# Performance work log

Measured on AMD Instinct MI355X. Metric: run time of the kernel, lower is better.

## Reference

```python
"""Hybrid streaming-encoder trunk: 4 post-norm (DeepNorm) residual layers over a shared
residual stream, interleaving two chunk-causal token mixers.

  layer i uses mixer (i mod 2):
    0 -> A: chunked softmax attention with a learned clipped relative-position bias
            (each frame reads its own 64-frame chunk and the previous 8 chunks)
    1 -> B: forgetting attention (FoX): softmax logits + sum_{s<j<=t} log f_j,
            per-frame causal, swept in 128-query blocks
  Each mixer branch is widened Mamba-block style: its single input projection
  yields q | k | v | z, and the attention output is multiplied by SiLU(z)
  before the output projection. There is no separate channel mixer.
  x <- LayerNorm(alpha * x + mixer(x)),  alpha = (2*DEPTH)^(1/4).

Inputs:  x (BATCH, SEQ, D_MODEL) float32 plus per-layer parameters.
Output:  (BATCH, SEQ, D_MODEL).
"""
import math
import jax, jax.numpy as jnp
from jax import lax

D_MODEL = 1024
BATCH = 8
SEQ = 8192
DEPTH = 4

CHUNK = 64
N_PAST_CHUNKS = 8
N_MIXERS = 2
N_HEADS = 16
HEAD_DIM = 64
MIX_WIDTH = N_HEADS * HEAD_DIM
MAX_REL = 128
Q_BLOCK = 128
N_A_LAYERS = (DEPTH + N_MIXERS - 1) // N_MIXERS
N_B_LAYERS = DEPTH // N_MIXERS
LN_EPS = 1e-5
NEG_INF = -1e30
DEEPNORM_ALPHA = (2.0 * DEPTH) ** 0.25
DEEPNORM_BETA = (8.0 * DEPTH) ** -0.25


def layer_norm(x, g, b):
    xf = x.astype(jnp.float32)
    mu = jnp.mean(xf, axis=-1, keepdims=True)
    var = jnp.mean(jnp.square(xf - mu), axis=-1, keepdims=True)
    y = (xf - mu) * lax.rsqrt(var + LN_EPS) * g.astype(jnp.float32) + b.astype(jnp.float32)
    return y.astype(x.dtype)


def split_heads(t):
    b, s, _ = t.shape
    return t.reshape(b, s, N_HEADS, HEAD_DIM).transpose(0, 2, 1, 3)


def merge_heads(t):
    b, h, s, d = t.shape
    return t.transpose(0, 2, 1, 3).reshape(b, s, h * d)


def chunk_relpos_attention(q, k, v, rel_bias):
    """q,k,v: (B,H,S,dh); rel_bias: (H, 2*MAX_REL+1). Each chunk attends to the
    gathered band of its own chunk plus the N_PAST_CHUNKS previous chunks."""
    b, h, s, d = q.shape
    n_chunks = s // CHUNK
    pad = N_PAST_CHUNKS * CHUNK
    band = (N_PAST_CHUNKS + 1) * CHUNK
    kp = jnp.pad(k, ((0, 0), (0, 0), (pad, 0), (0, 0)))
    vp = jnp.pad(v, ((0, 0), (0, 0), (pad, 0), (0, 0)))
    qi = jnp.arange(CHUNK)[:, None]
    kj = jnp.arange(band)[None, :]
    rel_idx = jnp.clip(qi - kj + pad, -MAX_REL, MAX_REL) + MAX_REL
    bias = rel_bias.astype(jnp.float32)[:, rel_idx]
    scale = 1.0 / math.sqrt(d)

    def one_chunk(c):
        start = c * CHUNK
        qc = lax.dynamic_slice_in_dim(q, start, CHUNK, axis=2)
        kc = lax.dynamic_slice_in_dim(kp, start, band, axis=2)
        vc = lax.dynamic_slice_in_dim(vp, start, band, axis=2)
        logits = jnp.einsum('bhqd,bhkd->bhqk', qc, kc).astype(jnp.float32) * scale + bias
        valid = (start - pad + jnp.arange(band)) >= 0
        logits = jnp.where(valid[None, None, None, :], logits, NEG_INF)
        p = jax.nn.softmax(logits, axis=-1).astype(v.dtype)
        return jnp.einsum('bhqk,bhkd->bhqd', p, vc)

    out = lax.map(one_chunk, jnp.arange(n_chunks))
    return out.transpose(1, 2, 0, 3, 4).reshape(b, h, s, d)


def forgetting_attention(q, k, v, log_f):
    """q,k,v: (B,H,S,dh); log_f: (B,H,S) float32 log forget gates.
    logit[t,s] = q_t.k_s/sqrt(dh) + F[t] - F[s], F = cumsum(log f), s <= t."""
    b, h, s, d = q.shape
    n_blocks = s // Q_BLOCK
    cum_f = jnp.cumsum(log_f, axis=-1)
    q_blocks = q.reshape(b, h, n_blocks, Q_BLOCK, d).transpose(2, 0, 1, 3, 4)
    f_blocks = cum_f.reshape(b, h, n_blocks, Q_BLOCK).transpose(2, 0, 1, 3)
    kpos = jnp.arange(s)
    scale = 1.0 / math.sqrt(d)

    def one_block(args):
        qb, fb, blk = args
        qpos = blk * Q_BLOCK + jnp.arange(Q_BLOCK)
        logits = jnp.einsum('bhqd,bhkd->bhqk', qb, k).astype(jnp.float32) * scale
        logits = logits + fb[..., :, None] - cum_f[..., None, :]
        mask = kpos[None, :] <= qpos[:, None]
        logits = jnp.where(mask[None, None], logits, NEG_INF)
        p = jax.nn.softmax(logits, axis=-1).astype(v.dtype)
        return jnp.einsum('bhqk,bhkd->bhqd', p, v)

    out = lax.map(one_block, (q_blocks, f_blocks, jnp.arange(n_blocks)))
    return out.transpose(1, 2, 0, 3, 4).reshape(b, h, s, d)


def mixer_a(x, w_in, rel_bias, w_out):
    h = x @ w_in
    q, k, v, z = jnp.split(h, 4, axis=-1)
    o = merge_heads(chunk_relpos_attention(split_heads(q), split_heads(k), split_heads(v), rel_bias))
    return (o * jax.nn.silu(z)) @ w_out


def mixer_b(x, w_in, w_f, b_f, w_out):
    h = x @ w_in
    q, k, v, z = jnp.split(h, 4, axis=-1)
    log_f = jax.nn.log_sigmoid((x @ w_f + b_f).astype(jnp.float32))
    log_f = log_f.transpose(0, 2, 1)
    o = merge_heads(forgetting_attention(split_heads(q), split_heads(k), split_heads(v), log_f))
    return (o * jax.nn.silu(z)) @ w_out


def _in_proj(key, n):
    w = jax.random.normal(key, (n, D_MODEL, 4 * MIX_WIDTH), jnp.float32) * D_MODEL ** -0.5
    col_scale = jnp.concatenate([
        jnp.ones((2 * MIX_WIDTH,), jnp.float32),
        jnp.full((MIX_WIDTH,), DEEPNORM_BETA, jnp.float32),
        jnp.ones((MIX_WIDTH,), jnp.float32)])
    return w * col_scale


def _out_proj(key, n):
    return jax.random.normal(key, (n, MIX_WIDTH, D_MODEL), jnp.float32) * (MIX_WIDTH ** -0.5) * DEEPNORM_BETA


def setup_inputs(seed: int = 0) -> dict:
    key = jax.random.key(seed)
    ks = jax.random.split(key, 10)
    x = jax.random.normal(ks[0], (BATCH, SEQ, D_MODEL), jnp.float32)
    w_in_a = _in_proj(ks[1], N_A_LAYERS)
    rel_bias_a = jax.random.normal(ks[2], (N_A_LAYERS, N_HEADS, 2 * MAX_REL + 1), jnp.float32) * 0.1
    w_out_a = _out_proj(ks[3], N_A_LAYERS)
    w_in_b = _in_proj(ks[4], N_B_LAYERS)
    w_f_b = jax.random.normal(ks[5], (N_B_LAYERS, D_MODEL, N_HEADS), jnp.float32) * D_MODEL ** -0.5
    b_f_b = 2.0 + 0.5 * jax.random.normal(ks[6], (N_B_LAYERS, N_HEADS), jnp.float32)
    w_out_b = _out_proj(ks[7], N_B_LAYERS)
    ln_g = 1.0 + 0.05 * jax.random.normal(ks[8], (DEPTH, D_MODEL), jnp.float32)
    ln_b = 0.02 * jax.random.normal(ks[9], (DEPTH, D_MODEL), jnp.float32)
    return {"x": x, "w_in_a": w_in_a, "rel_bias_a": rel_bias_a, "w_out_a": w_out_a,
            "w_in_b": w_in_b, "w_f_b": w_f_b, "b_f_b": b_f_b, "w_out_b": w_out_b,
            "ln_g": ln_g, "ln_b": ln_b}


def reference(x, w_in_a, rel_bias_a, w_out_a, w_in_b, w_f_b, b_f_b, w_out_b, ln_g, ln_b):
    for i in range(DEPTH):
        j = i // N_MIXERS
        if i % N_MIXERS == 0:
            y = mixer_a(x, w_in_a[j], rel_bias_a[j], w_out_a[j])
        else:
            y = mixer_b(x, w_in_b[j], w_f_b[j], b_f_b[j], w_out_b[j])
        x = layer_norm(DEEPNORM_ALPHA * x + y, ln_g[i], ln_b[i])
    return x
```

## Files before the change

### kernel.hip

```cpp
#include <hip/hip_runtime.h>
#include <hip/hip_cooperative_groups.h>
#include <cstdio>
#include <cstdint>
namespace cg = cooperative_groups;

typedef unsigned short bf16_t;
typedef short bf16x8 __attribute__((ext_vector_type(8)));
typedef float f32x4 __attribute__((ext_vector_type(4)));
typedef float f32x16 __attribute__((ext_vector_type(16)));
typedef unsigned u32x4 __attribute__((ext_vector_type(4)));
typedef unsigned u32x2 __attribute__((ext_vector_type(2)));

constexpr int DM = 1024, NB = 8, SEQ = 8192, MTOK = NB * SEQ, NH = 16, DEPTH = 4;
constexpr float LN_EPS = 1e-5f;
constexpr float ALPHA = 1.681792830507429f;
constexpr float LOG2E = 1.4426950408889634f;
constexpr int LDS_BYTES = 131072;

constexpr size_t WS_XB = 0;
constexpr size_t WS_QKVZ = WS_XB + (size_t)MTOK * 1024 * 2;
constexpr size_t WS_VT = WS_QKVZ + (size_t)MTOK * 4096 * 2;
constexpr size_t WS_G = WS_VT + (size_t)MTOK * 1024 * 2;
constexpr size_t WS_WIN = WS_G + (size_t)MTOK * 1024 * 2;
constexpr size_t WS_WOUT = WS_WIN + (size_t)DEPTH * 4096 * 1024 * 2;
constexpr size_t WS_F = WS_WOUT + (size_t)DEPTH * 1024 * 1024 * 2;
constexpr size_t WS_NRM = WS_F + (size_t)NB * NH * SEQ * 4;
constexpr size_t WS_CTR = WS_NRM + (size_t)2 * 1024 * 128 * 4;
constexpr size_t WS_END = WS_CTR + 256;

extern __shared__ __attribute__((aligned(16))) unsigned char g_shm[];

struct Params {
    const float* x; const float* w_in_a; const float* rel_bias_a; const float* w_out_a;
    const float* w_in_b; const float* w_f_b; const float* b_f_b; const float* w_out_b;
    const float* ln_g; const float* ln_b;
    float* out; unsigned char* ws;
};

typedef __bf16 bf16x2_t __attribute__((ext_vector_type(2)));
typedef float f32x2_t __attribute__((ext_vector_type(2)));
__device__ __forceinline__ unsigned cvt_pk_bf16(float lo, float hi) { const f32x2_t v = {lo, hi}; const bf16x2_t r = __builtin_convertvector(v, bf16x2_t); return __builtin_bit_cast(unsigned, r); }
__device__ __forceinline__ float ld_coh(const float* p) { return __hip_atomic_load(p, __ATOMIC_RELAXED, __HIP_MEMORY_SCOPE_AGENT); }
template <int CTRL> __device__ __forceinline__ float dpp_f(float v) { return __int_as_float(__builtin_amdgcn_update_dpp(0, __float_as_int(v), CTRL, 0xf, 0xf, false)); }
__device__ __forceinline__ float bf_lo(unsigned u) { return __uint_as_float(u << 16); }
__device__ __forceinline__ float bf_hi(unsigned u) { return __uint_as_float(u & 0xffff0000u); }

#define LAS __attribute__((address_space(3)))
constexpr int BK = 64, HALF = 128, HTB = HALF * BK * 2, GK = 1024;
__device__ __forceinline__ int lds_byte(int r, int c) { const int st = (r >> 4) * 2 + (c >> 5), rr = r & 15, cc = c & 31, ob = rr * 64 + cc * 2; return st * 1024 + (ob ^ (((ob >> 9) & 1) << 5)); }
__device__ __forceinline__ void stage_rc(int b, int& R, int& C) { const int st = b / 1024, sb = b % 1024, swz = sb ^ (((sb >> 9) & 1) << 5); R = (st >> 1) * 16 + swz / 64; C = (st & 1) * 32 + (swz % 64) / 2; }
__device__ __forceinline__ int perm32(int rho) { const int n = rho >> 4, i = rho & 15; return 8 * (i >> 2) + 4 * n + (i & 3); }

__device__ __forceinline__ void tile_map(int L, int nM, int nN, int& pm, int& pn) {
    const int nwg = nM * nN; int wgid = L;
    { const int q = nwg / 8, r = nwg % 8, xcd = wgid % 8, off = wgid / 8; wgid = (xcd < r ? xcd * (q + 1) : r * (q + 1) + (xcd - r) * q) + off; }
    const int nig = 8 * nN, gid = wgid / nig, fm = gid * 8, gsz = (nM - fm) < 8 ? (nM - fm) : 8;
    pm = fm + ((wgid % nig) % gsz); pn = (wgid % nig) / gsz;
}

struct Unit { int pm, pn; };
constexpr size_t TSTEP = (size_t)256 * GK * 2;
struct Sched {
    int mode;
    const char* XB; const char* W; int G, c;
    __device__ __forceinline__ bool next(int i, Unit& u) const {
        const long L = (long)i * G + c; if (L >= (mode == 0 ? 4096 : 1024)) return false;
        tile_map((int)L, 256, mode == 0 ? 16 : 4, u.pm, u.pn); return true;
    }
    __device__ __forceinline__ bool vt(const Unit& u) const { return mode == 0 && u.pn >= 8 && u.pn < 12; }
    __device__ __forceinline__ const char* pA(const Unit& u) const { return vt(u) ? W + (size_t)u.pn * TSTEP : XB + (size_t)u.pm * TSTEP; }
    __device__ __forceinline__ const char* pB(const Unit& u) const { return vt(u) ? XB + (size_t)u.pm * TSTEP : W + (size_t)u.pn * TSTEP; }
};
struct Epi {
    int mode; bf16_t* QKVZ; bf16_t* VT; const float* xin; float* of; float* nrm;
    __device__ __forceinline__ void operator()(const f32x4 (&acc)[2][2][4][2], const Unit& u, int wr, int wc, int fr, int fq) const {
        if (mode == 0) {
            bf16_t* ob; long ldo;
            if (u.pn >= 8 && u.pn < 12) { ob = VT + ((long)((u.pm >> 5) * 1024 + (u.pn - 8) * 256)) * SEQ + (u.pm & 31) * 256; ldo = SEQ; }
            else { ob = QKVZ + (long)u.pm * 256 * 4096 + u.pn * 256; ldo = 4096; }
            if (nrm && u.pn < 8) {
                const int which = u.pn >> 2, pnl = u.pn & 3;
#pragma unroll
                for (int ai = 0; ai < 2; ++ai)
#pragma unroll
                    for (int bj = 0; bj < 2; ++bj) {
                        float mx = 0.f;
#pragma unroll
                        for (int m = 0; m < 4; ++m) {
                            const f32x4 v0 = acc[ai][bj][m][0], v1 = acc[ai][bj][m][1];
                            float s = (v0[0] * v0[0] + v0[1] * v0[1]) + (v0[2] * v0[2] + v0[3] * v0[3]) + (v1[0] * v1[0] + v1[1] * v1[1]) + (v1[2] * v1[2] + v1[3] * v1[3]);
                            s += __shfl_xor(s, 16); s += __shfl_xor(s, 32);
                            mx = fmaxf(mx, s);
                        }
                        mx = fmaxf(mx, dpp_f<0xB1>(mx)); mx = fmaxf(mx, dpp_f<0x4E>(mx)); mx = fmaxf(mx, dpp_f<0x141>(mx)); mx = fmaxf(mx, dpp_f<0x140>(mx));
                        if (fr == 0 && fq == 0) nrm[((long)which * 1024 + (u.pm * 4 + 2 * ai + wr)) * 32 + pnl * 8 + 4 * bj + wc] = mx * 1.02f;
                    }
            }
#pragma unroll
            for (int ai = 0; ai < 2; ++ai)
#pragma unroll
                for (int m = 0; m < 4; ++m) {
                    bf16_t* rp = ob + (long)(ai * HALF + wr * 64 + m * 16 + fr) * ldo + wc * 32 + fq * 8;
#pragma unroll
                    for (int bj = 0; bj < 2; ++bj) {
                        const f32x4 v0 = acc[ai][bj][m][0], v1 = acc[ai][bj][m][1];
                        u32x4 w; w.x = cvt_pk_bf16(v0[0], v0[1]); w.y = cvt_pk_bf16(v0[2], v0[3]); w.z = cvt_pk_bf16(v1[0], v1[1]); w.w = cvt_pk_bf16(v1[2], v1[3]);
                        *(u32x4*)(rp + bj * HALF) = w;
                    }
                }
        } else {
            const long o = (long)u.pm * 256 * 1024 + u.pn * 256;
#pragma unroll
            for (int ai = 0; ai < 2; ++ai)
#pragma unroll
                for (int m = 0; m < 4; ++m) {
                    const long ro = o + (long)(ai * HALF + wr * 64 + m * 16 + fr) * 1024 + wc * 32 + fq * 8;
#pragma unroll
                    for (int bj = 0; bj < 2; ++bj)
#pragma unroll
                        for (int n = 0; n < 2; ++n) {
                            const f32x4 xv = *(const f32x4*)(xin + ro + bj * HALF + n * 4);
                            const f32x4 r = xv * ALPHA + acc[ai][bj][m][n];
                            *(f32x4*)(of + ro + bj * HALF + n * 4) = r;
                        }
                }
        }
    }
};

__device__ __forceinline__ void gemm_phase(LAS unsigned char* lds, const Sched& S, const Epi& E) {
    int tid = threadIdx.x; asm volatile("" : "+v"(tid));
    const int wid = __builtin_amdgcn_readfirstlane(tid >> 6), lane = tid & 63, wr = wid >> 2, wc = wid & 3, fr = lane & 15, fq = lane >> 4;
    constexpr int K = GK, nt = K / BK;
    unsigned voffA[2], voffB[2];
#pragma unroll
    for (int i = 0; i < 2; ++i) { int R, C; stage_rc(tid * 16 + i * 8192, R, C); const int Rb = (R & ~31) + perm32(R & 31);
        voffA[i] = (unsigned)(R * K + C) * 2u; voffB[i] = (unsigned)(Rb * K + C) * 2u; }
    constexpr size_t kstep = (size_t)(BK * 2);
    constexpr size_t hstep = (size_t)HALF * K * 2;
    const unsigned ldsw = (unsigned)wid * 1024u;
    const int aoff = lds_byte(wr * 64 + fr, fq * 8), boff = lds_byte(wc * 32 + fr, fq * 8);
#define PG8_SA(b, h) (((b) * 2 + (h)) * HTB)
#define PG8_SB(b, h) ((4 + (b) * 2 + (h)) * HTB)
#define PG8_STAGE(bufoff, gbase, voff) do { _Pragma("unroll") for (int _i = 0; _i < 2; ++_i) \
        __builtin_amdgcn_global_load_lds((const unsigned*)((const char*)(gbase) + (voff)[_i]), (LAS unsigned*)(lds + (bufoff) + ldsw + _i * 8192), 16, 0, 0); } while (0)
#define PG8_LDA(dst, b, h) do { _Pragma("unroll") for (int m = 0; m < 4; ++m) _Pragma("unroll") for (int k = 0; k < 2; ++k) dst[m][k] = *(const LAS bf16x8*)(lds + PG8_SA(b, h) + aoff + m * 2048 + k * 1024); } while (0)
#define PG8_LDB(dst, b, h) do { _Pragma("unroll") for (int n = 0; n < 2; ++n) _Pragma("unroll") for (int k = 0; k < 2; ++k) dst[n][k] = *(const LAS bf16x8*)(lds + PG8_SB(b, h) + boff + n * 2048 + k * 1024); } while (0)
#define PG8_MMA(ai, bj, At, Bt) do { __builtin_amdgcn_s_setprio(1); _Pragma("unroll") for (int m = 0; m < 4; ++m) _Pragma("unroll") for (int n = 0; n < 2; ++n) _Pragma("unroll") for (int k = 0; k < 2; ++k) \
        acc[ai][bj][m][n] = __builtin_amdgcn_mfma_f32_16x16x32_bf16(Bt[n][k], At[m][k], acc[ai][bj][m][n], 0, 0, 0); __builtin_amdgcn_s_setprio(0); } while (0)
#define PG8_WAIT_V(n) asm volatile("s_waitcnt vmcnt(" #n ")" ::: "memory")
#define PG8_WAIT_L(n) asm volatile("s_waitcnt lgkmcnt(" #n ")" ::: "memory")
#define PG8_BAR __builtin_amdgcn_s_barrier()
#define PG8_SCHED __builtin_amdgcn_sched_barrier(0)
    Unit cur, nxt; int ui = 0;
    if (!S.next(0, cur)) return;
    f32x4 acc[2][2][4][2];
#pragma unroll
    for (int a = 0; a < 2; ++a)
#pragma unroll
        for (int b = 0; b < 2; ++b)
#pragma unroll
            for (int m = 0; m < 4; ++m)
#pragma unroll
                for (int n = 0; n < 2; ++n) acc[a][b][m][n] = (f32x4){0.f, 0.f, 0.f, 0.f};
    bf16x8 At[4][2], B0[2][2], B1[2][2];
    const char* cA = S.pA(cur); const char* cB = S.pB(cur);
    PG8_STAGE(PG8_SB(0, 0), cB, voffB); PG8_STAGE(PG8_SB(0, 1), cB + hstep, voffB); PG8_STAGE(PG8_SA(0, 0), cA, voffA); PG8_STAGE(PG8_SA(0, 1), cA + hstep, voffA);
    if (wr == 1) PG8_BAR;
    PG8_WAIT_V(2); PG8_BAR;
    PG8_STAGE(PG8_SB(1, 0), cB + kstep, voffB); PG8_STAGE(PG8_SA(1, 0), cA + kstep, voffA); PG8_STAGE(PG8_SB(1, 1), cB + hstep + kstep, voffB);
    PG8_WAIT_V(6); PG8_BAR;
    for (;;) {
        const bool has_next = S.next(ui + 1, nxt);
        const char* nA = has_next ? S.pA(nxt) : cA; const char* nB = has_next ? S.pB(nxt) : cB;
        for (int t = 0; t < nt; t += 2) {
            const bool last = (t == nt - 2);
            const char* a1 = cA + (size_t)(t + 1) * kstep;
            const char* a2 = last ? nA : cA + (size_t)(t + 2) * kstep; const char* b2 = last ? nB : cB + (size_t)(t + 2) * kstep;
            const char* a3 = a2 + kstep; const char* b3 = b2 + kstep;
            PG8_LDB(B0, 0, 0); PG8_LDB(B1, 0, 1); PG8_SCHED; PG8_LDA(At, 0, 0); PG8_STAGE(PG8_SA(1, 1), a1 + hstep, voffA);
            PG8_WAIT_V(8); PG8_WAIT_L(0); PG8_BAR; PG8_MMA(0, 0, At, B0); PG8_MMA(0, 1, At, B1); PG8_BAR; PG8_SCHED;
            PG8_LDA(At, 0, 1); PG8_STAGE(PG8_SB(0, 0), b2, voffB); PG8_STAGE(PG8_SB(0, 1), b2 + hstep, voffB); PG8_STAGE(PG8_SA(0, 0), a2, voffA);
            PG8_WAIT_V(8); PG8_WAIT_L(0); PG8_BAR; PG8_MMA(1, 0, At, B0); PG8_MMA(1, 1, At, B1); PG8_BAR; PG8_SCHED;
            PG8_LDB(B0, 1, 0); PG8_LDB(B1, 1, 1); PG8_SCHED; PG8_LDA(At, 1, 0); PG8_STAGE(PG8_SA(0, 1), a2 + hstep, voffA);
            PG8_WAIT_V(8); PG8_WAIT_L(0); PG8_BAR; PG8_MMA(0, 0, At, B0); PG8_MMA(0, 1, At, B1); PG8_BAR; PG8_SCHED;
            PG8_LDA(At, 1, 1); PG8_STAGE(PG8_SB(1, 0), b3, voffB); PG8_STAGE(PG8_SB(1, 1), b3 + hstep, voffB); PG8_STAGE(PG8_SA(1, 0), a3, voffA);
            PG8_WAIT_V(8); PG8_WAIT_L(0); PG8_BAR; PG8_MMA(1, 0, At, B0); PG8_MMA(1, 1, At, B1); PG8_BAR; PG8_SCHED;
        }
        if (wr == 0) PG8_BAR;
        E(acc, cur, wr, wc, fr, fq);
        if (!has_next) break;
#pragma unroll
        for (int a = 0; a < 2; ++a)
#pragma unroll
            for (int b = 0; b < 2; ++b)
#pragma unroll
                for (int m = 0; m < 4; ++m)
#pragma unroll
                    for (int n = 0; n < 2; ++n) acc[a][b][m][n] = (f32x4){0.f, 0.f, 0.f, 0.f};
        cur = nxt; cA = nA; cB = nB; ++ui;
        if (wr == 1) PG8_BAR;
    }
    PG8_WAIT_V(0);
    PG8_BAR;
#undef PG8_SA
#undef PG8_SB
#undef PG8_STAGE
#undef PG8_LDA
#undef PG8_LDB
#undef PG8_MMA
}

constexpr int KROW = 144, VROW = 136;
constexpr int L_KB = 0, L_VB = 2 * 64 * KROW, L_FB = L_VB + 2 * 64 * VROW, L_RELB = L_FB + 512, L_OST = L_RELB + 1280, L_UW = L_OST + 8 * 32 * KROW, L_ATT_END = L_UW + 8 * 128 * 4;
static_assert(L_ATT_END <= LDS_BYTES, "lds");
constexpr float TH_DEFER = 8.0f;
constexpr float PRUNE_NAT = 60.0f;

template <int MODE>
__device__ __forceinline__ void attn_unit(const bf16_t* __restrict__ QKVZ, const bf16_t* __restrict__ VT, const float* __restrict__ aux,
                                          bf16_t* __restrict__ G, int b, int h, int qb, int jlo, const float* __restrict__ nrm) {
    unsigned char* lds = g_shm;
    int tid = threadIdx.x; asm volatile("" : "+v"(tid));
    const int w = tid >> 6, lane = tid & 63, q = lane & 31, hh = lane >> 5;
    const int r0 = qb * 256 + w * 32, t = r0 + q;
    const int jhi = qb * 4 + 3, cw = qb * 4 + (w >> 1);
    const int lrow = tid >> 3, lch = tid & 7;
    const bf16_t* kbase = QKVZ + ((long)(b * SEQ + lrow)) * 4096 + 1024 + h * 64 + lch * 8;
    const bf16_t* vbase = VT + ((long)((b * NH + h) * 64 + lrow)) * SEQ + lch * 8;
    const float* fbase = aux + (long)(b * NH + h) * SEQ;
    constexpr float SC = 0.125f * LOG2E;

    __syncthreads();
    bf16x8 qf[4];
    {
        const bf16_t* qp = QKVZ + ((long)(b * SEQ + t)) * 4096 + h * 64 + hh * 8;
#pragma unroll
        for (int ks = 0; ks < 4; ++ks) qf[ks] = *(const bf16x8*)(qp + ks * 16);
    }
    float Ft = 0.f;
    if (MODE == 1) Ft = fbase[t] * LOG2E;
    u32x4 k0r, v0r, k1r, v1r, k2r, v2r; float f0r = 0.f, f1r = 0.f, f2r = 0.f;
    k0r = *(const u32x4*)(kbase + (long)jhi * 64 * 4096);       v0r = *(const u32x4*)(vbase + jhi * 64);
    k1r = *(const u32x4*)(kbase + (long)(jhi - 1) * 64 * 4096); v1r = *(const u32x4*)(vbase + (jhi - 1) * 64);
    k2r = *(const u32x4*)(kbase + (long)(jhi - 2) * 64 * 4096); v2r = *(const u32x4*)(vbase + (jhi - 2) * 64);
    if (MODE == 1) { if (tid < 64) { f0r = fbase[jhi * 64 + tid]; f1r = fbase[(jhi - 1) * 64 + tid]; f2r = fbase[(jhi - 2) * 64 + tid]; } }
    u32x4 zpre[4];
#pragma unroll
    for (int i = 0; i < 4; ++i) zpre[i] = *(const u32x4*)(QKVZ + (long)(b * SEQ + r0 + (lane >> 3) + 8 * i) * 4096 + 3072 + h * 64 + (lane & 7) * 8);
    if (MODE == 1) {
        int* JL = (int*)(lds + L_RELB);
        const float* NQ = nrm + ((long)(b * 128)) * 32 + 2 * h;
        const float* NK = nrm + ((long)(1024 + b * 128)) * 32 + 2 * h;
        float Qa = 0.f, Qb = 0.f, Bd = 0.f;
#pragma unroll
        for (int i = 0; i < 4; ++i) { Qa = fmaxf(Qa, sqrtf(ld_coh(NQ + (4 * qb + i) * 32))); Qb = fmaxf(Qb, sqrtf(ld_coh(NQ + (4 * qb + i) * 32 + 1))); }
#pragma unroll
        for (int i = 0; i < 4; ++i) Bd = fmaxf(Bd, Qa * sqrtf(ld_coh(NK + (4 * qb + i) * 32)) + Qb * sqrtf(ld_coh(NK + (4 * qb + i) * 32 + 1)));
        if (tid == 0) *JL = 4 * qb;
        __syncthreads();
        if (tid < 4 * qb) {
            const float Bj = Qa * sqrtf(ld_coh(NK + tid * 32)) + Qb * sqrtf(ld_coh(NK + tid * 32 + 1));
            const float Dj = ld_coh(fbase + 256 * qb) - ld_coh(fbase + 64 * tid + 63);
            if (!((Bj + Bd) * 0.125f + Dj < -PRUNE_NAT)) atomicMin(JL, tid);
        }
        __syncthreads();
        jlo = *JL;
        float* UW = (float*)(lds + L_UW) + w * 128;
        const float qa = sqrtf(ld_coh(NQ + cw * 32)), qbb = sqrtf(ld_coh(NQ + cw * 32 + 1));
        const float Fr0 = ld_coh(fbase + r0);
        for (int jr = lane; jr < cw - jlo; jr += 64) {
            const int j = jlo + jr;
            const float ka = sqrtf(ld_coh(NK + j * 32)), kb = sqrtf(ld_coh(NK + j * 32 + 1));
            UW[jr] = (qa * ka + qbb * kb) * SC + (Fr0 - ld_coh(fbase + 64 * j + 63)) * LOG2E;
        }
    }
    if (MODE == 0) { if (tid < 257) ((float*)(lds + L_RELB))[tid] = aux[h * 257 + tid] * LOG2E; }

    f32x16 O0, O1;
#pragma unroll
    for (int i = 0; i < 16; ++i) { O0[i] = 0.f; O1[i] = 0.f; }
    float m_run = 0.f, l_run = 0.f, m_min = -1e30f;
    bool first = true;

    auto LOADT = [&](u32x4& kr, u32x4& vr, float& fr_, int jj) __attribute__((always_inline)) {
        if (jj >= jlo) {
            kr = *(const u32x4*)(kbase + (long)jj * 64 * 4096);
            vr = *(const u32x4*)(vbase + jj * 64);
            if (MODE == 1) { if (tid < 64) fr_ = fbase[jj * 64 + tid]; }
        }
    };
    auto STEP = [&](u32x4& kreg, u32x4& vreg, float& freg, int j) __attribute__((always_inline)) {
        const int buf = (jhi - j) & 1;
        unsigned char* KB = lds + L_KB + buf * 64 * KROW;
        unsigned char* VB = lds + L_VB + buf * 64 * VROW;
        float* FB = (float*)(lds + L_FB + buf * 256);
        *(u32x4*)(KB + lrow * KROW + lch * 16) = kreg;
        *(u32x2*)(VB + lrow * VROW + lch * 16) = (u32x2){vreg.x, vreg.y};
        *(u32x2*)(VB + lrow * VROW + lch * 16 + 8) = (u32x2){vreg.z, vreg.w};
        if (MODE == 1) { if (tid < 64) FB[tid] = freg * LOG2E; }
        __syncthreads();
        LOADT(kreg, vreg, freg, j - 3);
        bool active;
        if (MODE == 0) active = (j >= cw - 8 && j <= cw);
        else {
            active = (j <= cw);
            if (j < cw) { const float ub = ((const float*)(lds + L_UW))[w * 128 + (j - jlo)]; if (ub - m_min < -PRUNE_NAT * LOG2E) active = false; }
        }
        if (active) {
            f32x16 s0, s1;
#pragma unroll
            for (int i = 0; i < 16; ++i) { s0[i] = 0.f; s1[i] = 0.f; }
#pragma unroll
            for (int ks = 0; ks < 4; ++ks) {
                const bf16x8 k0 = *(const bf16x8*)(KB + q * KROW + (16 * ks + 8 * hh) * 2);
                const bf16x8 k1 = *(const bf16x8*)(KB + (32 + q) * KROW + (16 * ks + 8 * hh) * 2);
                s0 = __builtin_amdgcn_mfma_f32_32x32x16_bf16(k0, qf[ks], s0, 0, 0, 0);
                s1 = __builtin_amdgcn_mfma_f32_32x32x16_bf16(k1, qf[ks], s1, 0, 0, 0);
            }
            if (MODE == 0) {
                const float* RB = (const float*)(lds + L_RELB);
                if (r0 - (64 * j + 63) >= 128) {
                    const float cb = RB[256] - m_run;
#pragma unroll
                    for (int i = 0; i < 16; ++i) { s0[i] = s0[i] * SC + cb; s1[i] = s1[i] * SC + cb; }
                } else {
#pragma unroll
                    for (int i = 0; i < 16; ++i) {
                        const int kl = (i & 3) + 8 * (i >> 2) + 4 * hh;
                        int rel0 = t - (64 * j + kl), rel1 = rel0 - 32;
                        rel0 = rel0 < -128 ? -128 : (rel0 > 128 ? 128 : rel0);
                        rel1 = rel1 < -128 ? -128 : (rel1 > 128 ? 128 : rel1);
                        s0[i] = s0[i] * SC + (RB[rel0 + 128] - m_run);
                        s1[i] = s1[i] * SC + (RB[rel1 + 128] - m_run);
                    }
                }
            } else {
                const bool diag = (j == cw);
                const float base = Ft - m_run;
#pragma unroll
                for (int g = 0; g < 4; ++g) {
                    const f32x4 f0 = *(const f32x4*)(FB + 8 * g + 4 * hh);
                    const f32x4 f1 = *(const f32x4*)(FB + 32 + 8 * g + 4 * hh);
#pragma unroll
                    for (int e = 0; e < 4; ++e) {
                        const int i = 4 * g + e;
                        float x0 = s0[i] * SC + (base - f0[e]);
                        float x1 = s1[i] * SC + (base - f1[e]);
                        if (diag) {
                            const int sp = 64 * j + 8 * g + 4 * hh + e;
                            if (sp > t) x0 = -1e30f;
                            if (sp + 32 > t) x1 = -1e30f;
                        }
                        s0[i] = x0; s1[i] = x1;
                    }
                }
            }
            float mx = s0[0];
#pragma unroll
            for (int i = 1; i < 16; ++i) mx = fmaxf(mx, s0[i]);
#pragma unroll
            for (int i = 0; i < 16; ++i) mx = fmaxf(mx, s1[i]);
            if (first || __any(mx > TH_DEFER)) {
                mx = fmaxf(mx, __shfl_xor(mx, 32));
                float d;
                if (first) { d = mx; }
                else {
                    d = fmaxf(mx, 0.f);
                    const float al = __builtin_amdgcn_exp2f(-d);
                    l_run *= al;
#pragma unroll
                    for (int i = 0; i < 16; ++i) { O0[i] *= al; O1[i] *= al; }
                }
                m_run += d;
#pragma unroll
                for (int i = 0; i < 16; ++i) { s0[i] -= d; s1[i] -= d; }
                first = false;
                if (MODE == 1) {
                    float mm = m_run;
#pragma unroll
                    for (int o = 32; o >= 1; o >>= 1) mm = fminf(mm, __shfl_xor(mm, o));
                    m_min = mm;
                }
            }
            float ps = 0.f;
#pragma unroll
            for (int i = 0; i < 16; ++i) { s0[i] = __builtin_amdgcn_exp2f(s0[i]); s1[i] = __builtin_amdgcn_exp2f(s1[i]); ps += s0[i] + s1[i]; }
            l_run += ps;
#pragma unroll
            for (int s = 0; s < 4; ++s) {
                u32x4 pw;
                if (s < 2) { pw.x = cvt_pk_bf16(s0[8 * s + 0], s0[8 * s + 1]); pw.y = cvt_pk_bf16(s0[8 * s + 2], s0[8 * s + 3]); pw.z = cvt_pk_bf16(s0[8 * s + 4], s0[8 * s + 5]); pw.w = cvt_pk_bf16(s0[8 * s + 6], s0[8 * s + 7]); }
                else { const int sp = s - 2; pw.x = cvt_pk_bf16(s1[8 * sp + 0], s1[8 * sp + 1]); pw.y = cvt_pk_bf16(s1[8 * sp + 2], s1[8 * sp + 3]); pw.z = cvt_pk_bf16(s1[8 * sp + 4], s1[8 * sp + 5]); pw.w = cvt_pk_bf16(s1[8 * sp + 6], s1[8 * sp + 7]); }
                const bf16x8 pf = __builtin_bit_cast(bf16x8, pw);
                {
                    const u32x2 lo = *(const u32x2*)(VB + q * VROW + (16 * s + 4 * hh) * 2);
                    const u32x2 hi = *(const u32x2*)(VB + q * VROW + (16 * s + 8 + 4 * hh) * 2);
                    const bf16x8 vf = __builtin_bit_cast(bf16x8, ((u32x4){lo.x, lo.y, hi.x, hi.y}));
                    O0 = __builtin_amdgcn_mfma_f32_32x32x16_bf16(vf, pf, O0, 0, 0, 0);
                }
                {
                    const u32x2 lo = *(const u32x2*)(VB + (32 + q) * VROW + (16 * s + 4 * hh) * 2);
                    const u32x2 hi = *(const u32x2*)(VB + (32 + q) * VROW + (16 * s + 8 + 4 * hh) * 2);
                    const bf16x8 vf = __builtin_bit_cast(bf16x8, ((u32x4){lo.x, lo.y, hi.x, hi.y}));
                    O1 = __builtin_amdgcn_mfma_f32_32x32x16_bf16(vf, pf, O1, 0, 0, 0);
                }
            }
        }
    };
    for (int j = jhi; j >= jlo; j -= 3) {
        STEP(k0r, v0r, f0r, j);
        if (j - 1 >= jlo) STEP(k1r, v1r, f1r, j - 1);
        if (j - 2 >= jlo) STEP(k2r, v2r, f2r, j - 2);
    }
    const float lt = l_run + __shfl_xor(l_run, 32);
    const float inv = 1.0f / lt;
    unsigned char* OST = lds + L_OST + w * 32 * KROW;
#pragma unroll
    for (int g = 0; g < 4; ++g) {
        u32x2 w0, w1;
        w0.x = cvt_pk_bf16(O0[4 * g + 0] * inv, O0[4 * g + 1] * inv); w0.y = cvt_pk_bf16(O0[4 * g + 2] * inv, O0[4 * g + 3] * inv);
        w1.x = cvt_pk_bf16(O1[4 * g + 0] * inv, O1[4 * g + 1] * inv); w1.y = cvt_pk_bf16(O1[4 * g + 2] * inv, O1[4 * g + 3] * inv);
        *(u32x2*)(OST + q * KROW + (8 * g + 4 * hh) * 2) = w0;
        *(u32x2*)(OST + q * KROW + (32 + 8 * g + 4 * hh) * 2) = w1;
    }
    __syncthreads();
#pragma unroll
    for (int i = 0; i < 4; ++i) {
        const int row = (lane >> 3) + 8 * i, ch = lane & 7;
        const u32x4 o8 = *(const u32x4*)(OST + row * KROW + ch * 16);
        const long tok = (long)(b * SEQ + r0 + row);
        const u32x4 z8 = zpre[i];
        u32x4 r8;
#pragma unroll
        for (int e = 0; e < 4; ++e) {
            const unsigned ou = o8[e], zu = z8[e];
            const float z0 = bf_lo(zu), z1 = bf_hi(zu);
            const float g0 = bf_lo(ou) * z0 / (1.0f + __expf(-z0));
            const float g1 = bf_hi(ou) * z1 / (1.0f + __expf(-z1));
            r8[e] = cvt_pk_bf16(g0, g1);
        }
        *(u32x4*)(G + tok * 1024 + h * 64 + ch * 8) = r8;
    }
}

__device__ __forceinline__ void transpose_w(const float* __restrict__ src, int N, bf16_t* __restrict__ dst, int tile) {
    float* T = (float*)g_shm;
    int tid = threadIdx.x; asm volatile("" : "+v"(tid));
    const int ntn = N / 64, kt = tile / ntn, ntl = tile % ntn, k0 = kt * 64, n0 = ntl * 64;
    __syncthreads();
#pragma unroll
    for (int e = 0; e < 8; ++e) { const int idx = tid + 512 * e, kk = idx >> 6, nn = idx & 63; T[kk * 65 + nn] = src[(long)(k0 + kk) * N + n0 + nn]; }
    __syncthreads();
#pragma unroll
    for (int e = 0; e < 4; ++e) { const int idx = tid + 512 * e, nn = idx >> 5, kp = idx & 31;
        *(unsigned*)(dst + (long)(n0 + nn) * 1024 + k0 + 2 * kp) = cvt_pk_bf16(T[(2 * kp) * 65 + nn], T[(2 * kp + 1) * 65 + nn]); }
}

__device__ __forceinline__ float log_sigmoid(float z) { return fminf(z, 0.f) - log1pf(expf(-fabsf(z))); }

__device__ __forceinline__ void ln_phase(float* __restrict__ io, bf16_t* __restrict__ XB, const float* __restrict__ g, const float* __restrict__ bta,
                                         const float* __restrict__ wf, const float* __restrict__ bf, float* __restrict__ LOGF) {
    int tid = threadIdx.x; asm volatile("" : "+v"(tid));
    const int w = tid >> 6, lane = tid & 63;
    f32x4* WF = (f32x4*)g_shm;
    if (wf) {
        __syncthreads();
        for (int idx = tid; idx < 4096; idx += 512) {
            const int ln = idx & 63, hq = (idx >> 6) & 3, ie = idx >> 8, k = 4 * (ln + 64 * (ie >> 2)) + (ie & 3);
            WF[idx] = *(const f32x4*)(wf + k * 16 + 4 * hq);
        }
        __syncthreads();
    }
    f32x4 gv[4], bv[4];
#pragma unroll
    for (int i = 0; i < 4; ++i) { gv[i] = *(const f32x4*)(g + 4 * (lane + 64 * i)); bv[i] = *(const f32x4*)(bta + 4 * (lane + 64 * i)); }
    const int rstride = gridDim.x * 8;
    f32x4 nv[4];
    {
        const int row = blockIdx.x * 8 + w;
        if (row < MTOK) {
#pragma unroll
            for (int i = 0; i < 4; ++i) nv[i] = *(const f32x4*)(io + (long)row * 1024 + 4 * (lane + 64 * i));
        }
    }
    for (int row = blockIdx.x * 8 + w; row < MTOK; row += rstride) {
        float* rp = io + (long)row * 1024;
        f32x4 v[4];
#pragma unroll
        for (int i = 0; i < 4; ++i) v[i] = nv[i];
        if (row + rstride < MTOK) {
#pragma unroll
            for (int i = 0; i < 4; ++i) nv[i] = *(const f32x4*)(io + (long)(row + rstride) * 1024 + 4 * (lane + 64 * i));
        }
        float s = 0.f;
#pragma unroll
        for (int i = 0; i < 4; ++i) s += (v[i][0] + v[i][1]) + (v[i][2] + v[i][3]);
#pragma unroll
        for (int o = 32; o >= 1; o >>= 1) s += __shfl_xor(s, o);
        const float mu = s * (1.0f / 1024.0f);
        float qs = 0.f;
#pragma unroll
        for (int i = 0; i < 4; ++i) { v[i] = v[i] - mu; qs += (v[i][0] * v[i][0] + v[i][1] * v[i][1]) + (v[i][2] * v[i][2] + v[i][3] * v[i][3]); }
#pragma unroll
        for (int o = 32; o >= 1; o >>= 1) qs += __shfl_xor(qs, o);
        const float rstd = 1.0f / sqrtf(qs * (1.0f / 1024.0f) + LN_EPS);
#pragma unroll
        for (int i = 0; i < 4; ++i) {
            v[i] = v[i] * rstd * gv[i] + bv[i];
            *(f32x4*)(rp + 4 * (lane + 64 * i)) = v[i];
            u32x2 pk; pk.x = cvt_pk_bf16(v[i][0], v[i][1]); pk.y = cvt_pk_bf16(v[i][2], v[i][3]);
            *(u32x2*)(XB + (long)row * 1024 + 4 * (lane + 64 * i)) = pk;
        }
        if (wf) {
            float a[16];
#pragma unroll
            for (int c = 0; c < 16; ++c) a[c] = 0.f;
#pragma unroll
            for (int i = 0; i < 4; ++i)
#pragma unroll
                for (int e = 0; e < 4; ++e) {
                    const float xv = v[i][e];
#pragma unroll
                    for (int hq = 0; hq < 4; ++hq) {
                        const f32x4 w4 = WF[((i * 4 + e) * 4 + hq) * 64 + lane];
                        a[4 * hq + 0] += xv * w4[0]; a[4 * hq + 1] += xv * w4[1]; a[4 * hq + 2] += xv * w4[2]; a[4 * hq + 3] += xv * w4[3];
                    }
                }
#pragma unroll
            for (int i = 0; i < 8; ++i) { const bool up = (lane & 32) != 0; const float send = up ? a[i] : a[i + 8], keep = up ? a[i + 8] : a[i]; a[i] = keep + __shfl_xor(send, 32); }
#pragma unroll
            for (int i = 0; i < 4; ++i) { const bool up = (lane & 16) != 0; const float send = up ? a[i] : a[i + 4], keep = up ? a[i + 4] : a[i]; a[i] = keep + __shfl_xor(send, 16); }
#pragma unroll
            for (int i = 0; i < 2; ++i) { const bool up = (lane & 8) != 0; const float send = up ? a[i] : a[i + 2], keep = up ? a[i + 2] : a[i]; a[i] = keep + __shfl_xor(send, 8); }
            { const bool up = (lane & 4) != 0; const float send = up ? a[0] : a[1], keep = up ? a[1] : a[0]; a[0] = keep + __shfl_xor(send, 4); }
            a[0] += __shfl_xor(a[0], 2); a[0] += __shfl_xor(a[0], 1);
            if ((lane & 3) == 0) {
                const int hd = ((lane >> 5) & 1) * 8 + ((lane >> 4) & 1) * 4 + ((lane >> 3) & 1) * 2 + ((lane >> 2) & 1);
                const int bb = row / SEQ, ss = row % SEQ;
                LOGF[((long)(bb * NH + hd)) * SEQ + ss] = log_sigmoid(a[0] + bf[hd]);
            }
        }
    }
}

__device__ __forceinline__ void scan_phase(float* __restrict__ F) {
    float* red = (float*)g_shm;
    int tid = threadIdx.x; asm volatile("" : "+v"(tid));
    const int w = tid >> 6, lane = tid & 63;
    for (int bh = blockIdx.x; bh < NB * NH; bh += gridDim.x) {
        float* p = F + (long)bh * SEQ + tid * 16;
        f32x4 v[4];
#pragma unroll
        for (int i = 0; i < 4; ++i) v[i] = *(const f32x4*)(p + 4 * i);
        float run = 0.f;
#pragma unroll
        for (int i = 0; i < 4; ++i)
#pragma unroll
            for (int e = 0; e < 4; ++e) { run += v[i][e]; v[i][e] = run; }
        float inc = run;
#pragma unroll
        for (int o = 1; o < 64; o <<= 1) { const float y = __shfl_up(inc, o); if (lane >= o) inc += y; }
        __syncthreads();
        if (lane == 63) red[w] = inc;
        __syncthreads();
        float base = inc - run;
        for (int ww = 0; ww < w; ++ww) base += red[ww];
#pragma unroll
        for (int i = 0; i < 4; ++i) { v[i] = v[i] + base; *(f32x4*)(p + 4 * i) = v[i]; }
    }
}

__device__ __forceinline__ void grid_bar(unsigned* ctr, unsigned target) {
    __syncthreads();
    if (threadIdx.x == 0) {
        __builtin_amdgcn_fence(__ATOMIC_RELEASE, "agent");
        __hip_atomic_fetch_add(ctr, 1u, __ATOMIC_RELAXED, __HIP_MEMORY_SCOPE_AGENT);
        while (__hip_atomic_load(ctr, __ATOMIC_RELAXED, __HIP_MEMORY_SCOPE_AGENT) < target) __builtin_amdgcn_s_sleep(4);
        __builtin_amdgcn_fence(__ATOMIC_ACQUIRE, "agent");
    }
    __syncthreads();
}

__global__ void __launch_bounds__(512, 2) fwd_megakernel(Params p) {
    cg::grid_group grid = cg::this_grid();
    bf16_t* XB = (bf16_t*)(p.ws + WS_XB);
    bf16_t* QKVZ = (bf16_t*)(p.ws + WS_QKVZ);
    bf16_t* VT = (bf16_t*)(p.ws + WS_VT);
    bf16_t* G = (bf16_t*)(p.ws + WS_G);
    bf16_t* WIN = (bf16_t*)(p.ws + WS_WIN);
    bf16_t* WOUT = (bf16_t*)(p.ws + WS_WOUT);
    float* F = (float*)(p.ws + WS_F);
    float* NRM = (float*)(p.ws + WS_NRM);
    unsigned* CTR = (unsigned*)(p.ws + WS_CTR);
    unsigned bar_gen = 0;
#define GRID_BAR() do { ++bar_gen; grid_bar(CTR, bar_gen * gridDim.x); } while (0)
    const int tid = threadIdx.x;
    LAS unsigned char* lds = (LAS unsigned char*)g_shm;

    {
        const long nvec = (long)MTOK * 1024 / 8;
#pragma unroll 4
        for (long i = (long)blockIdx.x * 512 + tid; i < nvec; i += (long)gridDim.x * 512) {
            const f32x4 a = *(const f32x4*)(p.x + i * 8), c = *(const f32x4*)(p.x + i * 8 + 4);
            u32x4 o; o.x = cvt_pk_bf16(a[0], a[1]); o.y = cvt_pk_bf16(a[2], a[3]); o.z = cvt_pk_bf16(c[0], c[1]); o.w = cvt_pk_bf16(c[2], c[3]);
            *(u32x4*)(XB + i * 8) = o;
        }
        for (int u = blockIdx.x; u < DEPTH * 1280; u += gridDim.x) {
            const int l = u / 1280, tl = u % 1280;
            if (tl < 1024) {
                const float* src = ((l & 1) ? p.w_in_b : p.w_in_a) + (long)(l >> 1) * 1024 * 4096;
                transpose_w(src, 4096, WIN + (long)l * 4096 * 1024, tl);
            } else {
                const float* src = ((l & 1) ? p.w_out_b : p.w_out_a) + (long)(l >> 1) * 1024 * 1024;
                transpose_w(src, 1024, WOUT + (long)l * 1024 * 1024, tl - 1024);
            }
        }
    }
    grid.sync();

#pragma unroll 1
    for (int layer = 0; layer < DEPTH; ++layer) {
        const bool isB = (layer & 1) != 0;
        const bf16_t* Wi = WIN + (long)layer * 4096 * 1024;
        const bf16_t* Wo = WOUT + (long)layer * 1024 * 1024;
        if (isB) scan_phase(F);
        {
            Sched S; S.mode = 0; S.XB = (const char*)XB; S.W = (const char*)Wi; S.G = gridDim.x; S.c = blockIdx.x;
            Epi E; E.mode = 0; E.QKVZ = QKVZ; E.VT = VT; E.xin = nullptr; E.of = nullptr; E.nrm = isB ? NRM : nullptr;
            __syncthreads();
            gemm_phase(lds, S, E);
        }
        GRID_BAR();
        for (int u = blockIdx.x; u < 4096; u += gridDim.x) {
            const int c = u & 255, i = u >> 8, bh = i * 8 + (c & 7);
            int qb = c >> 3;
            if (isB && (i & 1)) qb = 31 - qb;
            const int b = bh >> 4, h = bh & 15;
            if (!isB) attn_unit<0>(QKVZ, VT, p.rel_bias_a + (long)(layer >> 1) * NH * 257, G, b, h, qb, (qb * 4 - 8) > 0 ? (qb * 4 - 8) : 0, nullptr);
            else attn_unit<1>(QKVZ, VT, F, G, b, h, qb, 0, NRM);
        }
        GRID_BAR();
        {
            Sched S; S.mode = 1; S.XB = (const char*)G; S.W = (const char*)Wo; S.G = gridDim.x; S.c = blockIdx.x;
            Epi E; E.mode = 1; E.QKVZ = nullptr; E.VT = nullptr; E.xin = (layer == 0) ? p.x : p.out; E.of = p.out; E.nrm = nullptr;
            __syncthreads();
            gemm_phase(lds, S, E);
        }
        GRID_BAR();
        {
            const bool nextB = (layer + 1 < DEPTH) && ((layer + 1) & 1);
            const int jn = (layer + 1) >> 1;
            ln_phase(p.out, XB, p.ln_g + layer * 1024, p.ln_b + layer * 1024,
                     nextB ? p.w_f_b + (long)jn * 1024 * 16 : nullptr, nextB ? p.b_f_b + jn * 16 : nullptr, F);
        }
        if (layer + 1 < DEPTH) GRID_BAR();
    }
}

extern "C" void kernel_launch(void* const* d_in, const int* in_sizes, int n_in, void* d_out, int out_size, void* d_ws, size_t ws_size, hipStream_t stream) {
    static int grid_blocks = 0;
    if (grid_blocks == 0) {
        if (ws_size < WS_END) { fprintf(stderr, "kernel_launch: workspace too small (%zu < %zu)\n", ws_size, (size_t)WS_END); grid_blocks = -1; return; }
        int dev = 0, cus = 0, per_cu = 0;
        hipGetDevice(&dev);
        hipDeviceGetAttribute(&cus, hipDeviceAttributeMultiprocessorCount, dev);
        hipFuncSetAttribute((const void*)fwd_megakernel, hipFuncAttributeMaxDynamicSharedMemorySize, LDS_BYTES);
        hipOccupancyMaxActiveBlocksPerMultiprocessor(&per_cu, (const void*)fwd_megakernel, 512, LDS_BYTES);
        if (per_cu < 1) { fprintf(stderr, "kernel_launch: occupancy query says %d blocks per CU\n", per_cu); per_cu = 1; }
        grid_blocks = cus * 1;
        (void)hipGetLastError();
    }
    if (grid_blocks < 0) return;
    if (hipMemsetAsync((char*)d_ws + WS_CTR, 0, 256, stream) != hipSuccess) { fprintf(stderr, "kernel_launch: memset of the barrier counter failed\n"); return; }
    Params p{};
    p.x = (const float*)d_in[0]; p.w_in_a = (const float*)d_in[1]; p.rel_bias_a = (const float*)d_in[2]; p.w_out_a = (const float*)d_in[3];
    p.w_in_b = (const float*)d_in[4]; p.w_f_b = (const float*)d_in[5]; p.b_f_b = (const float*)d_in[6]; p.w_out_b = (const float*)d_in[7];
    p.ln_g = (const float*)d_in[8]; p.ln_b = (const float*)d_in[9];
    p.out = (float*)d_out; p.ws = (unsigned char*)d_ws;
    void* args[] = {&p};
    hipError_t e = hipLaunchCooperativeKernel((const void*)fwd_megakernel, dim3(grid_blocks), dim3(512), args, LDS_BYTES, stream);
    if (e != hipSuccess) fprintf(stderr, "cooperative launch failed: %s (grid %d)\n", hipGetErrorString(e), grid_blocks);
}
```

Measured before the change: 5.835 ms.

## Align out-proj tile ownership with LayerNorm rows to drop a grid barrier

The output-projection GEMM schedule now gives each block whole 256-row panels, covering all four N tiles. The LayerNorm phase walks exactly the rows of the panels that block produced, so the grid-wide barrier between them becomes a block-level __syncthreads. The bf16 copy of the activations is also skipped after the last layer. The panel-per-block mapping loses the grouped tile_map locality and may balance load worse when the grid size does not divide 256 panels.

```diff
diff --git a/kernel.hip b/kernel.hip
--- a/kernel.hip
+++ b/kernel.hip
@@ -64,8 +64,9 @@
     int mode;
     const char* XB; const char* W; int G, c;
     __device__ __forceinline__ bool next(int i, Unit& u) const {
-        const long L = (long)i * G + c; if (L >= (mode == 0 ? 4096 : 1024)) return false;
-        tile_map((int)L, 256, mode == 0 ? 16 : 4, u.pm, u.pn); return true;
+        if (mode == 1) { const int panel = c + (i >> 2) * G; if (panel >= 256) return false; u.pm = panel; u.pn = i & 3; return true; }
+        const long L = (long)i * G + c; if (L >= 4096) return false;
+        tile_map((int)L, 256, 16, u.pm, u.pn); return true;
     }
     __device__ __forceinline__ bool vt(const Unit& u) const { return mode == 0 && u.pn >= 8 && u.pn < 12; }
     __device__ __forceinline__ const char* pA(const Unit& u) const { return vt(u) ? W + (size_t)u.pn * TSTEP : XB + (size_t)u.pm * TSTEP; }
@@ -475,23 +476,25 @@
     f32x4 gv[4], bv[4];
 #pragma unroll
     for (int i = 0; i < 4; ++i) { gv[i] = *(const f32x4*)(g + 4 * (lane + 64 * i)); bv[i] = *(const f32x4*)(bta + 4 * (lane + 64 * i)); }
-    const int rstride = gridDim.x * 8;
+    const int G_ = gridDim.x, c_ = blockIdx.x;
+    const int nri = (c_ < 256) ? ((256 - c_ + G_ - 1) / G_) * 32 : 0;
+    auto row_of = [&](int ri) __attribute__((always_inline)) { return (c_ + (ri >> 5) * G_) * 256 + w + 8 * (ri & 31); };
     f32x4 nv[4];
-    {
-        const int row = blockIdx.x * 8 + w;
-        if (row < MTOK) {
-#pragma unroll
-            for (int i = 0; i < 4; ++i) nv[i] = *(const f32x4*)(io + (long)row * 1024 + 4 * (lane + 64 * i));
-        }
-    }
-    for (int row = blockIdx.x * 8 + w; row < MTOK; row += rstride) {
+    if (nri > 0) {
+        const int row = row_of(0);
+#pragma unroll
+        for (int i = 0; i < 4; ++i) nv[i] = *(const f32x4*)(io + (long)row * 1024 + 4 * (lane + 64 * i));
+    }
+    for (int ri = 0; ri < nri; ++ri) {
+        const int row = row_of(ri);
         float* rp = io + (long)row * 1024;
         f32x4 v[4];
 #pragma unroll
         for (int i = 0; i < 4; ++i) v[i] = nv[i];
-        if (row + rstride < MTOK) {
-#pragma unroll
-            for (int i = 0; i < 4; ++i) nv[i] = *(const f32x4*)(io + (long)(row + rstride) * 1024 + 4 * (lane + 64 * i));
+        if (ri + 1 < nri) {
+            const int nrow = row_of(ri + 1);
+#pragma unroll
+            for (int i = 0; i < 4; ++i) nv[i] = *(const f32x4*)(io + (long)nrow * 1024 + 4 * (lane + 64 * i));
         }
         float s = 0.f;
 #pragma unroll
@@ -509,8 +512,8 @@
         for (int i = 0; i < 4; ++i) {
             v[i] = v[i] * rstd * gv[i] + bv[i];
             *(f32x4*)(rp + 4 * (lane + 64 * i)) = v[i];
-            u32x2 pk; pk.x = cvt_pk_bf16(v[i][0], v[i][1]); pk.y = cvt_pk_bf16(v[i][2], v[i][3]);
-            *(u32x2*)(XB + (long)row * 1024 + 4 * (lane + 64 * i)) = pk;
+            if (XB) { u32x2 pk; pk.x = cvt_pk_bf16(v[i][0], v[i][1]); pk.y = cvt_pk_bf16(v[i][2], v[i][3]);
+                *(u32x2*)(XB + (long)row * 1024 + 4 * (lane + 64 * i)) = pk; }
         }
         if (wf) {
             float a[16];
@@ -647,11 +650,11 @@
             __syncthreads();
             gemm_phase(lds, S, E);
         }
-        GRID_BAR();
+        __syncthreads();
         {
             const bool nextB = (layer + 1 < DEPTH) && ((layer + 1) & 1);
             const int jn = (layer + 1) >> 1;
-            ln_phase(p.out, XB, p.ln_g + layer * 1024, p.ln_b + layer * 1024,
+            ln_phase(p.out, (layer + 1 < DEPTH) ? XB : nullptr, p.ln_g + layer * 1024, p.ln_b + layer * 1024,
                      nextB ? p.w_f_b + (long)jn * 1024 * 16 : nullptr, nextB ? p.b_f_b + jn * 16 : nullptr, F);
         }
         if (layer + 1 < DEPTH) GRID_BAR();
```

New measurement: 5.757 ms. Within noise of the previous version (-1.3%).
